# Optimization experiments

Hardware: AMD Instinct MI355X
Metric: run time of the kernel (lower is better)

The kernel has to match this reference:

```python
import math
import jax
import jax.numpy as jnp
from jax import lax
import numpy as np

D_MODEL = 2048
BATCH = 2
SEQ = 16384
DEPTH = 2

HEAD_DIM = 64
NSA_HEADS = 16
NSA_KV_HEADS = 2
NSA_HPG = NSA_HEADS // NSA_KV_HEADS
CMP_LEN = 32
CMP_STRIDE = 16
CMP_HIDDEN = 128
SLC_BLOCK = 64
N_SELECT = 16
NSA_WINDOW = 512
FORCE_BONUS = 1e4
SWA_HEADS = 16
SWA_KV_HEADS = 2
SWA_HPG = SWA_HEADS // SWA_KV_HEADS
SWA_WINDOW = 128
REL_BUCKETS = 32
REL_EXACT = 16
REL_MAX_DIST = 2048
PEER_HEADS = 8
PEER_NKEYS = 128
PEER_EXPERTS = PEER_NKEYS * PEER_NKEYS
PEER_QDIM = 256
PEER_TOPK = 16
PEER_CHUNK = 128

Q_BLOCK = 128
NEG = -1e30
RMS_EPS = 1e-6
NSA_Q_W = NSA_HEADS * HEAD_DIM
NSA_KV_W = NSA_KV_HEADS * HEAD_DIM
NSA_GATE_W = NSA_HEADS * 3
SWA_Q_W = SWA_HEADS * HEAD_DIM
SWA_KV_W = SWA_KV_HEADS * HEAD_DIM
MIX_WIDTH = NSA_Q_W + SWA_Q_W
PROJ_SPLITS = (NSA_Q_W, NSA_KV_W, NSA_KV_W, NSA_KV_W, NSA_KV_W, NSA_KV_W, NSA_KV_W, NSA_GATE_W, SWA_Q_W, SWA_KV_W, SWA_KV_W)
PROJ_WIDTH = sum(PROJ_SPLITS)
SLC_OFFSETS = (-1, 0, 1, 2, 3)
SLC_WEIGHTS = (1.0, 2.0, 2.0, 2.0, 1.0)


def rmsnorm(x, g):
    xf = x.astype(jnp.float32)
    y = xf * lax.rsqrt(jnp.mean(xf * xf, axis=-1, keepdims=True) + RMS_EPS)
    return (y * g.astype(jnp.float32)).astype(x.dtype)


def rel_bucket(dist):
    d = jnp.maximum(dist, 0)
    n_log = REL_BUCKETS - REL_EXACT
    large = REL_EXACT + (jnp.log(jnp.maximum(d, 1).astype(jnp.float32) / REL_EXACT)
                         / math.log(REL_MAX_DIST / REL_EXACT) * n_log).astype(jnp.int32)
    large = jnp.minimum(large, REL_BUCKETS - 1)
    return jnp.where(d < REL_EXACT, d, large)


def masked_softmax(logits, valid):
    p = jax.nn.softmax(jnp.where(valid, logits, NEG), axis=-1)
    return jnp.where(valid, p, 0.0)


def compress(k, pos, w1, w2):
    B, S, G, Dh = k.shape
    chunks = k.reshape(B, S // CMP_STRIDE, CMP_STRIDE, G, Dh)
    blocks = jnp.concatenate([chunks[:, :-1], chunks[:, 1:]], axis=2)
    blocks = blocks + pos[None, None, :, None, :]
    flat = jnp.moveaxis(blocks, 3, 2).reshape(B, blocks.shape[1], G, CMP_LEN * Dh)
    return jax.nn.gelu(flat @ w1) @ w2


def hybrid_mixer(xn, w_in, cmp_pos_k, cmp_w1_k, cmp_w2_k, cmp_pos_v, cmp_w1_v, cmp_w2_v,
                 sinks, rel_bias, w_out):
    B, S, _ = xn.shape
    f32 = jnp.float32
    GA, GB = NSA_KV_HEADS, SWA_KV_HEADS
    NS = S // SLC_BLOCK
    n_sel = min(N_SELECT, NS)
    scale = HEAD_DIM ** -0.5
    offs = [int(c) for c in np.cumsum(PROJ_SPLITS)[:-1]]
    (q_a, kc, vc, ks, vs, kw, vw, gate_a, q_b, k_b, v_b) = jnp.split(xn @ w_in, offs, axis=-1)

    q_a = q_a.reshape(B, S, GA, NSA_HPG, HEAD_DIM)
    q_b = q_b.reshape(B, S, GB, SWA_HPG, HEAD_DIM)
    gate_a = jax.nn.sigmoid(gate_a).reshape(B, S, GA, NSA_HPG, 3)
    kc_c = compress(kc.reshape(B, S, GA, HEAD_DIM), cmp_pos_k, cmp_w1_k, cmp_w2_k)
    vc_c = compress(vc.reshape(B, S, GA, HEAD_DIM), cmp_pos_v, cmp_w1_v, cmp_w2_v)
    n_cmp = kc_c.shape[1]
    cmp_end = jnp.arange(n_cmp) * CMP_STRIDE + CMP_LEN - 1
    ks_blk = ks.reshape(B, NS, SLC_BLOCK, GA, HEAD_DIM).transpose(0, 3, 1, 2, 4)
    vs_blk = vs.reshape(B, NS, SLC_BLOCK, GA, HEAD_DIM).transpose(0, 3, 1, 2, 4)
    pad_a = ((0, 0), (NSA_WINDOW, 0), (0, 0), (0, 0))
    kw_pad = jnp.pad(kw.reshape(B, S, GA, HEAD_DIM), pad_a)
    vw_pad = jnp.pad(vw.reshape(B, S, GA, HEAD_DIM), pad_a)
    pad_b = ((0, 0), (SWA_WINDOW, 0), (0, 0), (0, 0))
    kb_pad = jnp.pad(k_b.reshape(B, S, GB, HEAD_DIM), pad_b)
    vb_pad = jnp.pad(v_b.reshape(B, S, GB, HEAD_DIM), pad_b)

    bias_a = rel_bias[:, :NSA_HEADS].reshape(REL_BUCKETS, GA, NSA_HPG).astype(f32)
    bias_b = rel_bias[:, NSA_HEADS:].reshape(REL_BUCKETS, GB, SWA_HPG).astype(f32)
    sink = sinks.astype(f32).reshape(1, GB, SWA_HPG, 1, 1)
    b_idx = jnp.arange(B)[:, None, None, None]
    g_idx = jnp.arange(GA)[None, :, None, None]
    blk_ids = jnp.arange(NS)
    slc_tok = jnp.arange(SLC_BLOCK)

    def token_bias(table, dist):
        return table[rel_bucket(dist)].transpose(2, 3, 0, 1)

    def query_block(i):
        q0 = i * Q_BLOCK
        pos_q = q0 + jnp.arange(Q_BLOCK)
        qa = lax.dynamic_slice_in_dim(q_a, q0, Q_BLOCK, axis=1)
        dt = qa.dtype

        dist_c = pos_q[:, None] - cmp_end[None, :]
        lg_c = jnp.einsum('bqghd,bcgd->bghqc', qa, kc_c, preferred_element_type=f32) * scale
        p_cmp = masked_softmax(lg_c + token_bias(bias_a, dist_c), dist_c >= 0)
        o_cmp = jnp.einsum('bghqc,bcgd->bqghd', p_cmp.astype(dt), vc_c)

        imp = jnp.pad(p_cmp.sum(axis=2), ((0, 0), (0, 0), (0, 0), (1, 1)))
        imp_s = jnp.zeros(imp.shape[:-1] + (NS,), f32)
        for r, w in zip(SLC_OFFSETS, SLC_WEIGHTS):
            imp_s = imp_s + w * imp[..., r + 1: r + 2 + 4 * (NS - 1): 4]
        cb = pos_q[:, None] // SLC_BLOCK
        j = blk_ids[None, :]
        forced = (j == 0) | (j == cb) | (j == cb - 1)
        score = jnp.where(j > cb, NEG, imp_s + jnp.where(forced, FORCE_BONUS, 0.0))
        _, sel = lax.top_k(score, n_sel)
        ks_g = ks_blk[b_idx, g_idx, sel].reshape(B, GA, Q_BLOCK, n_sel * SLC_BLOCK, HEAD_DIM)
        vs_g = vs_blk[b_idx, g_idx, sel].reshape(B, GA, Q_BLOCK, n_sel * SLC_BLOCK, HEAD_DIM)
        kpos = (sel[..., None] * SLC_BLOCK + slc_tok).reshape(B, GA, Q_BLOCK, n_sel * SLC_BLOCK)
        dist_s = pos_q[:, None] - kpos
        bias_s = jnp.moveaxis(bias_a[rel_bucket(dist_s), g_idx], -1, 2)
        lg_s = jnp.einsum('bqghd,bgqkd->bghqk', qa, ks_g, preferred_element_type=f32) * scale
        p_s = masked_softmax(lg_s + bias_s, (dist_s >= 0)[:, :, None])
        o_slc = jnp.einsum('bghqk,bgqkd->bqghd', p_s.astype(dt), vs_g)

        La = Q_BLOCK + NSA_WINDOW
        kwin = lax.dynamic_slice_in_dim(kw_pad, q0, La, axis=1)
        vwin = lax.dynamic_slice_in_dim(vw_pad, q0, La, axis=1)
        kpos_w = q0 - NSA_WINDOW + jnp.arange(La)
        dist_w = pos_q[:, None] - kpos_w[None, :]
        valid_w = (dist_w >= 0) & (dist_w < NSA_WINDOW) & (kpos_w[None, :] >= 0)
        lg_w = jnp.einsum('bqghd,blgd->bghql', qa, kwin, preferred_element_type=f32) * scale
        p_w = masked_softmax(lg_w + token_bias(bias_a, dist_w), valid_w)
        o_win = jnp.einsum('bghql,blgd->bqghd', p_w.astype(dt), vwin)

        g = lax.dynamic_slice_in_dim(gate_a, q0, Q_BLOCK, axis=1)
        o_a = g[..., 0:1] * o_cmp + g[..., 1:2] * o_slc + g[..., 2:3] * o_win

        qb = lax.dynamic_slice_in_dim(q_b, q0, Q_BLOCK, axis=1)
        Lb = Q_BLOCK + SWA_WINDOW
        kbw = lax.dynamic_slice_in_dim(kb_pad, q0, Lb, axis=1)
        vbw = lax.dynamic_slice_in_dim(vb_pad, q0, Lb, axis=1)
        kpos_b = q0 - SWA_WINDOW + jnp.arange(Lb)
        dist_b = pos_q[:, None] - kpos_b[None, :]
        valid_b = (dist_b >= 0) & (dist_b < SWA_WINDOW) & (kpos_b[None, :] >= 0)
        lg_b = jnp.einsum('bqghd,blgd->bghql', qb, kbw, preferred_element_type=f32) * scale
        lg_b = jnp.where(valid_b, lg_b + token_bias(bias_b, dist_b), NEG)
        m = jnp.maximum(lg_b.max(axis=-1, keepdims=True), sink)
        e = jnp.exp(lg_b - m)
        p_b = e / (e.sum(axis=-1, keepdims=True) + jnp.exp(sink - m))
        o_b = jnp.einsum('bghql,blgd->bqghd', p_b.astype(dt), vbw)

        return jnp.concatenate([o_a.reshape(B, Q_BLOCK, NSA_Q_W),
                                o_b.reshape(B, Q_BLOCK, SWA_Q_W)], axis=-1)

    out = lax.map(query_block, jnp.arange(S // Q_BLOCK))
    out = out.transpose(1, 0, 2, 3).reshape(B, S, MIX_WIDTH)
    return out @ w_out


def peer(xn, wq, subkeys, u, v):
    B, S, D = xn.shape
    T = B * S
    xt = xn.reshape(T, D)
    q = (xt @ wq).reshape(T, PEER_HEADS, 2, PEER_QDIM // 2).astype(jnp.float32)
    s1 = jnp.einsum('thd,nd->thn', q[:, :, 0], subkeys[0].astype(jnp.float32))
    s2 = jnp.einsum('thd,nd->thn', q[:, :, 1], subkeys[1].astype(jnp.float32))
    v1, i1 = lax.top_k(s1, PEER_TOPK)
    v2, i2 = lax.top_k(s2, PEER_TOPK)
    cand = (v1[..., :, None] + v2[..., None, :]).reshape(T, PEER_HEADS, PEER_TOPK * PEER_TOPK)
    sc, ci = lax.top_k(cand, PEER_TOPK)
    e1 = jnp.take_along_axis(i1, ci // PEER_TOPK, axis=-1)
    e2 = jnp.take_along_axis(i2, ci % PEER_TOPK, axis=-1)
    idx = e1 * PEER_NKEYS + e2
    gate = jax.nn.softmax(sc, axis=-1).astype(xn.dtype)
    n_ch = T // PEER_CHUNK

    def chunk(args):
        xc, ic, gc = args
        h = jax.nn.gelu(jnp.einsum('cd,chkd->chk', xc, u[ic]))
        return jnp.einsum('chk,chkd->cd', gc * h, v[ic])

    out = lax.map(chunk, (xt.reshape(n_ch, PEER_CHUNK, D),
                          idx.reshape(n_ch, PEER_CHUNK, PEER_HEADS, PEER_TOPK),
                          gate.reshape(n_ch, PEER_CHUNK, PEER_HEADS, PEER_TOPK)))
    return out.reshape(B, S, D)


def setup_inputs(seed: int = 0) -> dict:
    key = jax.random.key(seed)
    ks = jax.random.split(key, 18)

    def nrm(k, shape, s):
        return jax.random.normal(k, shape, jnp.float32) * s

    return {
        'x': nrm(ks[0], (BATCH, SEQ, D_MODEL), 1.0),
        'attn_norm': 1.0 + nrm(ks[1], (DEPTH, D_MODEL), 0.02),
        'w_in': nrm(ks[2], (DEPTH, D_MODEL, PROJ_WIDTH), D_MODEL ** -0.5),
        'cmp_pos_k': nrm(ks[3], (DEPTH, CMP_LEN, HEAD_DIM), 0.1),
        'cmp_w1_k': nrm(ks[4], (DEPTH, CMP_LEN * HEAD_DIM, CMP_HIDDEN), (CMP_LEN * HEAD_DIM) ** -0.5),
        'cmp_w2_k': nrm(ks[5], (DEPTH, CMP_HIDDEN, HEAD_DIM), CMP_HIDDEN ** -0.5),
        'cmp_pos_v': nrm(ks[6], (DEPTH, CMP_LEN, HEAD_DIM), 0.1),
        'cmp_w1_v': nrm(ks[7], (DEPTH, CMP_LEN * HEAD_DIM, CMP_HIDDEN), (CMP_LEN * HEAD_DIM) ** -0.5),
        'cmp_w2_v': nrm(ks[8], (DEPTH, CMP_HIDDEN, HEAD_DIM), CMP_HIDDEN ** -0.5),
        'sinks': nrm(ks[9], (DEPTH, SWA_HEADS), 0.5),
        'w_out': nrm(ks[10], (DEPTH, MIX_WIDTH, D_MODEL), MIX_WIDTH ** -0.5),
        'ffn_norm': 1.0 + nrm(ks[11], (DEPTH, D_MODEL), 0.02),
        'peer_wq': nrm(ks[12], (DEPTH, D_MODEL, PEER_HEADS * PEER_QDIM), D_MODEL ** -0.5),
# ... rest of the reference not shown
```

## Files before the change

### kernel.hip

```cpp
#include <hip/hip_runtime.h>
#include <cstdio>
#include <cstdint>
__device__ __forceinline__ int opaque_tid() { int t = threadIdx.x; asm volatile("" : "+v"(t)); return t; }
namespace pg8 {
#define PG8_LAS __attribute__((address_space(3)))
typedef unsigned short bf16_t;
typedef short bf16x8 __attribute__((ext_vector_type(8)));
typedef float f32x4 __attribute__((ext_vector_type(4)));
typedef unsigned u32x4 __attribute__((ext_vector_type(4)));
constexpr int BM = 256, BK = 64, HALF = 128, HTB = HALF * BK * 2  , STAGE_BYTES = 8 * HTB, NXCD = 8, WGM = 8;

__host__ __device__ __forceinline__ int lds_byte(int r, int c) { const int st = (r >> 4) * 2 + (c >> 5), rr = r & 15, cc = c & 31, ob = rr * 64 + cc * 2; return st * 1024 + (ob ^ (((ob >> 9) & 1) << 5)); }
__host__ __device__ __forceinline__ void stage_rc(int b, int& R, int& C) { const int st = b / 1024, sb = b % 1024, swz = sb ^ (((sb >> 9) & 1) << 5); R = (st >> 1) * 16 + swz / 64; C = (st & 1) * 32 + (swz % 64) / 2; }
__host__ __device__ __forceinline__ int perm32(int rho) { const int n = rho >> 4, i = rho & 15; return 8 * (i >> 2) + 4 * n + (i & 3); }

struct Unit { int pm, pn; };
struct Gemm { const bf16_t* A; const bf16_t* Bt; int M, N, K; };

struct StaticOrder {
    int nM, nN, nwg, G, c;
    __host__ __device__ void init(int M, int N, int G_, int c_) { nM = M / BM; nN = N / BM; nwg = nM * nN; G = G_; c = c_; }
    __host__ __device__ bool next(int i, Unit& u) const {
        const long L = (long)i * G + c; if (L >= nwg) return false;
        int wgid = (int)L; { const int q = nwg / NXCD, r = nwg % NXCD, xcd = wgid % NXCD, off = wgid / NXCD; wgid = (xcd < r ? xcd * (q + 1) : r * (q + 1) + (xcd - r) * q) + off; }
// ... 755 lines not shown
                }
#pragma unroll
                for (int grp = 0; grp < 4; ++grp) {
                    float wa = 2.f * (s[4 * grp] + s[4 * grp + 1] + s[4 * grp + 2]) + s[4 * grp + 3], wb = s[4 * grp + 3];
                    wa = sum8_dpp(wa); wb = sum8_dpp(wb);
                    const int j = t * 8 + 2 * grp + hi;
                    if (h == 0) {
                        (void)__hip_atomic_fetch_add(imp + ql * 257 + j, wa, __ATOMIC_RELAXED, __HIP_MEMORY_SCOPE_WORKGROUP);
                        (void)__hip_atomic_fetch_add(imp + ql * 257 + j + 1, wb, __ATOMIC_RELAXED, __HIP_MEMORY_SCOPE_WORKGROUP);
                    }
                }
                pv32r(s, vf, o0, o1);
#pragma unroll
                for (int kk = 0; kk < 4; ++kk) kc[kk] = kn[kk];
            }
#pragma unroll
            for (int r = 0; r < 16; ++r) { olds[c * 65 + crow(r, hi)] = gt0 * o0[r]; olds[c * 65 + 32 + crow(r, hi)] = gt0 * o1[r]; }
        }
        LDS_WAIT();
        {
            const int tq = lane >> 4, sub = lane & 15;
            const int qp = q0 + tq, cb = qp >> 6;
            float v[16];
#pragma unroll
            for (int i = 0; i < 16; ++i) { const int j = sub + 16 * i; v[i] = (j >= 1 && j <= cb - 2) ? imp[tq * 257 + j] : -1.f; }
            int n = (cb < 2 ? cb : 2) + 1;
            if (sub == 0) {
                sel[tq * 16 + 0] = 0;
                if (cb >= 1) sel[tq * 16 + n - 1] = cb;
                if (cb >= 2) sel[tq * 16 + 1] = cb - 1;
            }
#pragma unroll 1
            for (int k = 0; k < 13; ++k) {
                float bv = v[0]; int bj = sub;
#pragma unroll
                for (int i = 1; i < 16; ++i) { if (v[i] > bv) { bv = v[i]; bj = sub + 16 * i; } }
                { const float ov = DPPF(bv, 0xB1); const int oj = DPPI(bj, 0xB1); if (ov > bv || (ov == bv && oj < bj)) { bv = ov; bj = oj; } }
                { const float ov = DPPF(bv, 0x4E); const int oj = DPPI(bj, 0x4E); if (ov > bv || (ov == bv && oj < bj)) { bv = ov; bj = oj; } }
                { const float ov = DPPF(bv, 0x141); const int oj = DPPI(bj, 0x141); if (ov > bv || (ov == bv && oj < bj)) { bv = ov; bj = oj; } }
                { const float ov = DPPF(bv, 0x140); const int oj = DPPI(bj, 0x140); if (ov > bv || (ov == bv && oj < bj)) { bv = ov; bj = oj; } }
                if (bv >= 0.f) {
                    if (sub == 0) sel[tq * 16 + n] = bj;
                    n += 1;
#pragma unroll
                    for (int i = 0; i < 16; ++i) { if (bj == sub + 16 * i) v[i] = -1.f; }
                }
            }
            if (sub == 0) nsel[tq] = n;
        }
        LDS_WAIT();
        {
            const int hh = lane & 15, qd = lane >> 4, hd = hh & 7;
            const LAS float* bias_s = bias + (g * 8 + hd) * 32;
            const float b31s = bias_s[31];

#pragma unroll 1
            for (int qi = 0; qi < 4; ++qi) {
                const int qp = q0 + qi;
                const bf16_t* pr = Pb + (size_t)qp * NP;
                bf16x8 qf[2];
#pragma unroll
                for (int kk = 0; kk < 2; ++kk) qf[kk] = *(const bf16x8*)(pr + C_QA + (g * 8 + hd) * 64 + kk * 32 + qd * 8);
                float qs2 = sumsq8(qf[0]) + sumsq8(qf[1]); qs2 += __shfl_xor(qs2, 16); qs2 += __shfl_xor(qs2, 32);
                const float m = sqrtf(qs2) * knS + bmaxA; float l = 0.f;
                const bool lowc = hh < 8;
                const bf16x8 zero8 = {0, 0, 0, 0, 0, 0, 0, 0};
                bf16x8 qlo[2], qhi[2];
#pragma unroll
                for (int kk = 0; kk < 2; ++kk) { qlo[kk] = lowc ? qf[kk] : zero8; qhi[kk] = lowc ? zero8 : qf[kk]; }
                const int hs = hh >> 3;
                f32x4 o[4];
#pragma unroll
                for (int dt = 0; dt < 4; ++dt) o[dt] = (f32x4){0.f, 0.f, 0.f, 0.f};
                const int ns = __builtin_amdgcn_readfirstlane(nsel[qi]);
                int jb = __builtin_amdgcn_readfirstlane(sel[qi * 16]);
                bf16x8 ka[4][2];
#pragma unroll
                for (int t = 0; t < 4; ++t)
#pragma unroll
                    for (int kk = 0; kk < 2; ++kk) ka[t][kk] = *(const bf16x8*)(ksf + (size_t)jb * 4096 + ((t * 2 + kk) * 64 + lane) * 8);
#pragma unroll 1
                for (int k = 0; k < ns; ++k) {
                    bf16x8 va[2][4], kn[4][2];
#pragma unroll
                    for (int j = 0; j < 2; ++j)
#pragma unroll
                        for (int dt = 0; dt < 4; ++dt) va[j][dt] = *(const bf16x8*)(vst + (size_t)jb * 4096 + ((j * 4 + dt) * 64 + lane) * 8);
                    const int jn = __builtin_amdgcn_readfirstlane(sel[qi * 16 + (k + 1 < ns ? k + 1 : k)]);
#pragma unroll
                    for (int t = 0; t < 4; ++t)
#pragma unroll
                        for (int kk = 0; kk < 2; ++kk) kn[t][kk] = *(const bf16x8*)(ksf + (size_t)jn * 4096 + ((t * 2 + kk) * 64 + lane) * 8);
                    f32x4 s[2];
#pragma unroll
                    for (int u = 0; u < 2; ++u) {
                        s[u] = (f32x4){0.f, 0.f, 0.f, 0.f};
#pragma unroll
                        for (int kk = 0; kk < 2; ++kk) { s[u] = MFMA16(ka[2 * u][kk], qlo[kk], s[u]); s[u] = MFMA16(ka[2 * u + 1][kk], qhi[kk], s[u]); }
                    }
                    if (qp - (jb * 64 + 63) >= 1513) {
                        const float cst = b31s - m;
#pragma unroll
                        for (int u = 0; u < 2; ++u)
#pragma unroll
                            for (int r = 0; r < 4; ++r) s[u][r] = s[u][r] * SC2 + cst;
                    } else {
#pragma unroll
                        for (int u = 0; u < 2; ++u)
#pragma unroll
                            for (int r = 0; r < 4; ++r) {
                                const int dist = qp - (jb * 64 + 16 * (2 * u + hs) + 4 * qd + r);
                                const float bb = bias_s[rel_bucket(dist < 0 ? 0 : dist)];
                                s[u][r] = dist >= 0 ? s[u][r] * SC2 + (bb - m) : NEGF;
                            }
                    }
                    float sum = 0.f;
#pragma unroll
                    for (int u = 0; u < 2; ++u)
#pragma unroll
                        for (int r = 0; r < 4; ++r) { const float p = ex2(s[u][r]); s[u][r] = p; sum += p; }
                    l += sum;
                    {
                        const bf16x8 p8 = pack8(s[0][0], s[0][1], s[0][2], s[0][3], s[1][0], s[1][1], s[1][2], s[1][3]);
                        const bf16x8 plo = lowc ? p8 : zero8, phi = lowc ? zero8 : p8;
#pragma unroll
                        for (int dt = 0; dt < 4; ++dt) { o[dt] = MFMA16(va[0][dt], plo, o[dt]); o[dt] = MFMA16(va[1][dt], phi, o[dt]); }
                    }
                    jb = jn;
#pragma unroll
                    for (int t = 0; t < 4; ++t)
#pragma unroll
                        for (int kk = 0; kk < 2; ++kk) ka[t][kk] = kn[t][kk];
                }
                float lt = l + __shfl_xor(l, 16); lt += __shfl_xor(lt, 32); lt += __shfl_xor(lt, 8);
#pragma unroll
                for (int dt = 0; dt < 4; ++dt)
#pragma unroll
                    for (int r = 0; r < 4; ++r) o[dt][r] += __shfl_xor(o[dt][r], 8);
                const float gt1 = sigmoidf_(bf2f(Pb[(size_t)qp * NP + C_GATE + (g * 8 + hd) * 3 + 1]));
                const float inv = lt > 0.f ? gt1 / lt : 0.f;
                if (hh < 8) {
#pragma unroll
                    for (int dt = 0; dt < 4; ++dt)
#pragma unroll
                        for (int r = 0; r < 4; ++r) olds[(qi * 8 + hh) * 65 + 16 * dt + 4 * qd + r] += o[dt][r] * inv;
                }
            }
        }
        LDS_WAIT();
        {
            int lw = lane; asm volatile("" : "+v"(lw));
            const int c = lw & 31, hi = lw >> 5, h = c & 7, qpos = q0 + (c >> 3);
            const size_t mrow = (size_t)(b * S + qpos);
            const bf16_t* prow = P + mrow * NP;
            const float gt2 = sigmoidf_(bf2f(prow[C_GATE + (g * 8 + h) * 3 + 2]));
            bf16x8 qfw[4];
#pragma unroll
            for (int kk = 0; kk < 4; ++kk) qfw[kk] = *(const bf16x8*)(prow + C_QA + (g * 8 + h) * 64 + kk * 16 + hi * 8);
            float qnW; { float qn2 = sumsq8(qfw[0]) + sumsq8(qfw[1]) + sumsq8(qfw[2]) + sumsq8(qfw[3]); qn2 += __shfl_xor(qn2, 32); qnW = sqrtf(qn2); }
            float m = qnW * knW + bmaxA, l = 0.f;
            f32x16 o0, o1;
#pragma unroll
            for (int r = 0; r < 16; ++r) { o0[r] = 0.f; o1[r] = 0.f; }
            window_branch<512>(kwf, vwt, lw, qfw, lutW + h * LUTW_STRIDE + 32, q0, qpos, c, hi, m, l, o0, o1);
            const float lt = l + __shfl_xor(l, 32), inv = lt > 0.f ? gt2 / lt : 0.f;
            bf16_t* orow = O + mrow * D + (g * 8 + h) * 64;
#pragma unroll
            for (int dt = 0; dt < 2; ++dt)
#pragma unroll
                for (int q4 = 0; q4 < 4; ++q4) {
                    const f32x16& oo = dt ? o1 : o0;
                    const int d0 = dt * 32 + 8 * q4 + 4 * hi;
                    const float e0 = oo[4 * q4] * inv + olds[c * 65 + d0], e1 = oo[4 * q4 + 1] * inv + olds[c * 65 + d0 + 1];
                    const float e2 = oo[4 * q4 + 2] * inv + olds[c * 65 + d0 + 2], e3 = oo[4 * q4 + 3] * inv + olds[c * 65 + d0 + 3];
                    u32x2 w; w.x = pk2(e0, e1); w.y = pk2(e2, e3);
                    *(u32x2*)(orow + d0) = w;
                }
        }
        LDS_WAIT();
    }
}

DI unsigned ordf(float f) { const unsigned u = __builtin_bit_cast(unsigned, f); return (u & 0x80000000u) ? ~u : (u | 0x80000000u); }
DI float unordf(unsigned k) { const unsigned u = (k & 0x80000000u) ? (k & 0x7fffffffu) : ~k; return __builtin_bit_cast(float, u); }

DI void peer_half_topk(const bf16_t* qrow  , const bf16_t* subk  , int hi, int lane, LAS unsigned* ltop) {
    unsigned keys[64];
    asm volatile("" : "+v"(subk));
#pragma unroll
    for (int rt = 0; rt < 4; ++rt) {
        f32x16 acc;
#pragma unroll
        for (int r = 0; r < 16; ++r) acc[r] = 0.f;
#pragma unroll
        for (int kk = 0; kk < 8; ++kk) {
            const bf16x8 af = *(const bf16x8*)(subk + (size_t)(rt * 32) * 128 + kk * 16);
            const bf16x8 bf = *(const bf16x8*)(qrow + kk * 16);
            acc = MFMA32(af, bf, acc);
        }
#pragma unroll
        for (int r = 0; r < 16; ++r) { const int n = rt * 32 + crow(r, hi); keys[rt * 16 + r] = (ordf(acc[r]) & ~0x7Fu) | (unsigned)(127 - n); }
    }
#pragma unroll 1
    for (int k = 0; k < 16; ++k) {
        unsigned mx = keys[0];
#pragma unroll
        for (int i = 1; i < 64; ++i) mx = mx > keys[i] ? mx : keys[i];
        const unsigned om = (unsigned)__shfl_xor((int)mx, 32);
        mx = mx > om ? mx : om;
        ltop[k * 64 + lane] = mx;
#pragma unroll
        for (int i = 0; i < 64; ++i) keys[i] = keys[i] == mx ? 0u : keys[i];
    }
}

DI void phase_peer_select(const Args& a, int layer, LAS unsigned char* lds) {
    const int tid = opaque_tid(), lane = tid & 63, wave = tid >> 6;
    const int gw = blockIdx.x * 8 + wave, NGW = gridDim.x * 8;
    unsigned char* ws = a.ws;
    const bf16_t* Q2 = (const bf16_t*)(ws + WS_Q2);
    const bf16_t* subk = (const bf16_t*)(ws + WS_SUBK) + (size_t)layer * 2 * 128 * 128;
    int* IDX = (int*)(ws + WS_IDX);
    float* GATE = (float*)(ws + WS_GATE);
    LAS unsigned* lt1 = (LAS unsigned*)(lds + wave * 8192);
    LAS unsigned* lt2 = lt1 + 1024;
    const int c = lane & 31, hi = lane >> 5, tl = c >> 3, h = c & 7;
#pragma unroll 1
    for (int unit = gw; unit < M / 4; unit += NGW) {
        const size_t m = (size_t)unit * 4 + tl;
        const bf16_t* qrow = Q2 + m * D + h * 256 + hi * 8;
        peer_half_topk(qrow, subk + (size_t)c * 128 + hi * 8, hi, lane, lt1);
        peer_half_topk(qrow + 128, subk + 128 * 128 + (size_t)c * 128 + hi * 8, hi, lane, lt2);
        LDS_WAIT();
        unsigned t1[16], t2[16];
#pragma unroll
        for (int i = 0; i < 16; ++i) { t1[i] = lt1[i * 64 + lane]; t2[i] = lt2[i * 64 + lane]; }
        unsigned ck[16][16];
#pragma unroll
        for (int x = 0; x < 16; ++x)
#pragma unroll
            for (int y = 0; y < 16; ++y)
                if ((x + 1) * (y + 1) <= 16) ck[x][y] = (ordf(unordf(t1[x] & ~0x7Fu) + unordf(t2[y] & ~0x7Fu)) & ~0xFFu) | (unsigned)(255 - (x * 16 + y));
        const float scmax = unordf(ck[0][0] & ~0xFFu);
        int* ip = IDX + m * 128 + h * 16; float* gp = GATE + m * 128 + h * 16;
        float sum = 0.f;
#pragma unroll 1
        for (int k = 0; k < 16; ++k) {
            unsigned mx = 0u;
#pragma unroll
            for (int x = 0; x < 16; ++x)
#pragma unroll
                for (int y = 0; y < 16; ++y)
                    if ((x + 1) * (y + 1) <= 16) mx = mx > ck[x][y] ? mx : ck[x][y];
#pragma unroll
            for (int x = 0; x < 16; ++x)
#pragma unroll
                for (int y = 0; y < 16; ++y)
                    if ((x + 1) * (y + 1) <= 16) ck[x][y] = ck[x][y] == mx ? 0u : ck[x][y];
            const int ci = 255 - (int)(mx & 0xFFu);
            const int e = (int)(127u - (lt1[(ci >> 4) * 64 + lane] & 0x7Fu)) * 128 + (int)(127u - (lt2[(ci & 15) * 64 + lane] & 0x7Fu));
            const float ek = __expf(unordf(mx & ~0xFFu) - scmax);
            sum += ek;
            if (hi == 0) { ip[k] = e; gp[k] = ek; }
        }
        if (hi == 0) ((float*)(ws + WS_GSUM))[m * 8 + h] = 1.f / sum;
        LDS_WAIT();
    }
}

#define FP8_LO(w) __builtin_amdgcn_cvt_pk_f32_fp8((int)(w), false)
#define FP8_HI(w) __builtin_amdgcn_cvt_pk_f32_fp8((int)(w), true)
DI float dot16(const float (&x)[32], int o, const u32x4 w) {
    const f32x2 a0 = FP8_LO(w.x), a1 = FP8_HI(w.x), a2 = FP8_LO(w.y), a3 = FP8_HI(w.y), a4 = FP8_LO(w.z), a5 = FP8_HI(w.z), a6 = FP8_LO(w.w), a7 = FP8_HI(w.w);
    return (x[o + 0] * a0.x + x[o + 1] * a0.y + x[o + 2] * a1.x + x[o + 3] * a1.y) + (x[o + 4] * a2.x + x[o + 5] * a2.y + x[o + 6] * a3.x + x[o + 7] * a3.y)
         + (x[o + 8] * a4.x + x[o + 9] * a4.y + x[o + 10] * a5.x + x[o + 11] * a5.y) + (x[o + 12] * a6.x + x[o + 13] * a6.y + x[o + 14] * a7.x + x[o + 15] * a7.y);
}
DI float dot16p(const u32x4 xa, const u32x4 xb, const u32x4 w) {
    const f32x2 a0 = FP8_LO(w.x), a1 = FP8_HI(w.x), a2 = FP8_LO(w.y), a3 = FP8_HI(w.y), a4 = FP8_LO(w.z), a5 = FP8_HI(w.z), a6 = FP8_LO(w.w), a7 = FP8_HI(w.w);
    return (bflo(xa.x) * a0.x + bfhi(xa.x) * a0.y + bflo(xa.y) * a1.x + bfhi(xa.y) * a1.y) + (bflo(xa.z) * a2.x + bfhi(xa.z) * a2.y + bflo(xa.w) * a3.x + bfhi(xa.w) * a3.y)
         + (bflo(xb.x) * a4.x + bfhi(xb.x) * a4.y + bflo(xb.y) * a5.x + bfhi(xb.y) * a5.y) + (bflo(xb.z) * a6.x + bfhi(xb.z) * a6.y + bflo(xb.w) * a7.x + bfhi(xb.w) * a7.y);
}
DI void axpy16(float (&acc)[32], int o, float g, const u32x4 w) {
    const f32x2 a0 = FP8_LO(w.x), a1 = FP8_HI(w.x), a2 = FP8_LO(w.y), a3 = FP8_HI(w.y), a4 = FP8_LO(w.z), a5 = FP8_HI(w.z), a6 = FP8_LO(w.w), a7 = FP8_HI(w.w);
    acc[o + 0] += g * a0.x; acc[o + 1] += g * a0.y; acc[o + 2] += g * a1.x; acc[o + 3] += g * a1.y; acc[o + 4] += g * a2.x; acc[o + 5] += g * a2.y; acc[o + 6] += g * a3.x; acc[o + 7] += g * a3.y;
    acc[o + 8] += g * a4.x; acc[o + 9] += g * a4.y; acc[o + 10] += g * a5.x; acc[o + 11] += g * a5.y; acc[o + 12] += g * a6.x; acc[o + 13] += g * a6.y; acc[o + 14] += g * a7.x; acc[o + 15] += g * a7.y;
}
DI void gat_load8(const unsigned char* base, int idlo, int idhi, int g4, unsigned lo16, u32x4 (&buf)[8]) {
    const int ids = g4 < 16 ? idlo : idhi, e0 = (g4 & 15) * 4;
#pragma unroll
    for (int j = 0; j < 4; ++j) { const unsigned of = (unsigned)__shfl(ids, e0 + j) * (unsigned)D + lo16; buf[2 * j] = *(const u32x4*)(base + of); buf[2 * j + 1] = *(const u32x4*)(base + of + 1024u); }
}
DI float dots4(const u32x4 (&xp)[4], const u32x4 b0, const u32x4 b1, const u32x4 b2, const u32x4 b3, const u32x4 b4, const u32x4 b5, const u32x4 b6, const u32x4 b7, int lane) {
    const float d0 = dot16p(xp[0], xp[1], b0) + dot16p(xp[2], xp[3], b1); __builtin_amdgcn_sched_barrier(0);
    const float d1 = dot16p(xp[0], xp[1], b2) + dot16p(xp[2], xp[3], b3); __builtin_amdgcn_sched_barrier(0);
    const float d2 = dot16p(xp[0], xp[1], b4) + dot16p(xp[2], xp[3], b5); __builtin_amdgcn_sched_barrier(0);
    const float d3 = dot16p(xp[0], xp[1], b6) + dot16p(xp[2], xp[3], b7); __builtin_amdgcn_sched_barrier(0);
    const bool p1 = lane & 1, p2 = lane & 2;
    const float b0s = (p1 ? d1 : d0) + __shfl_xor(p1 ? d0 : d1, 1);
    const float b1s = (p1 ? d3 : d2) + __shfl_xor(p1 ? d2 : d3, 1);
    float cs = (p2 ? b1s : b0s) + __shfl_xor(p2 ? b0s : b1s, 2);
    cs += __shfl_xor(cs, 4); cs += __shfl_xor(cs, 8); cs += __shfl_xor(cs, 16); cs += __shfl_xor(cs, 32);
    return cs;
}
DI void phase_peer_u(const Args& a, int layer) {
    const int tid = opaque_tid(), lane = tid & 63, wave = tid >> 6;
    const int gw = blockIdx.x * 8 + wave, NGW = gridDim.x * 8;
    unsigned char* ws = a.ws;
    const bf16_t* XN = (const bf16_t*)(ws + WS_XN);
    const unsigned char* U = ws + WS_U + (size_t)layer * NEXP * D;
    const unsigned lo16 = (unsigned)lane * 16u;
    const int* IDX = (const int*)(ws + WS_IDX);
    float* GATE = (float*)(ws + WS_GATE);
    const float* GSUM = (const float*)(ws + WS_GSUM);
    int m = gw;
    if (m < M) {
        int idA = IDX[(size_t)m * 128 + lane], idB = IDX[(size_t)m * 128 + 64 + lane];
        u32x4 xp[4];
#pragma unroll
        for (int q = 0; q < 4; ++q) xp[q] = *(const u32x4*)(XN + (size_t)m * D + (q >> 1) * 1024 + lane * 16 + (q & 1) * 8);
        u32x4 cur[8];
        gat_load8(U, idA, idB, 0, lo16, cur);
#pragma unroll 1
        for (; m < M; m += NGW) {
            const int mn = m + NGW < M ? m + NGW : m;
            const int idAn = IDX[(size_t)mn * 128 + lane], idBn = IDX[(size_t)mn * 128 + 64 + lane];
            u32x4 xpn[4];
#pragma unroll
            for (int q = 0; q < 4; ++q) xpn[q] = *(const u32x4*)(XN + (size_t)mn * D + (q >> 1) * 1024 + lane * 16 + (q & 1) * 8);
            const float glA = GATE[(size_t)m * 128 + lane] * GSUM[(size_t)m * 8 + (lane >> 4)] * (1.f / V_SCALE);
            const float glB = GATE[(size_t)m * 128 + 64 + lane] * GSUM[(size_t)m * 8 + 4 + (lane >> 4)] * (1.f / V_SCALE);
            float ghA = 0.f, ghB = 0.f;
            const float rstdu = __builtin_bit_cast(float, __builtin_amdgcn_readfirstlane(__builtin_bit_cast(int, rsqrtf(wave_sum(lane < 32 ? ((const float*)(ws + WS_RSS))[((size_t)layer * M + m) * 32 + lane] : 0.f) * (1.f / D) + 1e-6f) * (1.f / U_SCALE))));
#pragma unroll 1
            for (int g4 = 0; g4 < 32; ++g4) {
                u32x4 nxt[8];
                if (g4 < 31) gat_load8(U, idA, idB, g4 + 1, lo16, nxt); else gat_load8(U, idAn, idBn, 0, lo16, nxt);
                const float c0 = dots4(xp, cur[0], cur[1], cur[2], cur[3], cur[4], cur[5], cur[6], cur[7], lane);
                const float hv = gelu_tanh(c0 * rstdu);
                const bool mine = (lane >> 2) == (g4 & 15);
                if (g4 < 16) ghA = mine ? hv * glA : ghA; else ghB = mine ? hv * glB : ghB;
#pragma unroll
                for (int j = 0; j < 8; ++j) cur[j] = nxt[j];
            }
            GATE[(size_t)m * 128 + lane] = ghA; GATE[(size_t)m * 128 + 64 + lane] = ghB;
            idA = idAn; idB = idBn;
#pragma unroll
            for (int q = 0; q < 4; ++q) xp[q] = xpn[q];
        }
    }
}
DI void gat_loadh(const unsigned char* base, int idlo, int idhi, int g8, unsigned lo16, u32x4 (&buf)[8]) {
    const int ids = g8 < 8 ? idlo : idhi, e0 = (g8 & 7) * 8;
#pragma unroll
    for (int j = 0; j < 8; ++j) buf[j] = *(const u32x4*)(base + ((unsigned)__shfl(ids, e0 + j) * (unsigned)D + lo16));
}
DI void axpy16h(float (&acc)[16], float g, const u32x4 w) {
    const f32x2 a0 = FP8_LO(w.x), a1 = FP8_HI(w.x), a2 = FP8_LO(w.y), a3 = FP8_HI(w.y), a4 = FP8_LO(w.z), a5 = FP8_HI(w.z), a6 = FP8_LO(w.w), a7 = FP8_HI(w.w);
    acc[0] += g * a0.x; acc[1] += g * a0.y; acc[2] += g * a1.x; acc[3] += g * a1.y; acc[4] += g * a2.x; acc[5] += g * a2.y; acc[6] += g * a3.x; acc[7] += g * a3.y;
    acc[8] += g * a4.x; acc[9] += g * a4.y; acc[10] += g * a5.x; acc[11] += g * a5.y; acc[12] += g * a6.x; acc[13] += g * a6.y; acc[14] += g * a7.x; acc[15] += g * a7.y;
}
DI void phase_peer_v(const Args& a, int layer, int ci) {
    const int tid = opaque_tid(), lane = tid & 63, wave = tid >> 6;
    const int gw = blockIdx.x * 8 + wave, NGW = gridDim.x * 8;
    unsigned char* ws = a.ws;
    const unsigned char* V = ws + WS_V + (size_t)layer * NEXP * D + ci * 1024;
    const unsigned lo16 = (unsigned)lane * 16u;
    const int* IDX = (const int*)(ws + WS_IDX);
    const float* GH = (const float*)(ws + WS_GATE);
    int m = gw;
    if (m < M) {
        int idA = IDX[(size_t)m * 128 + lane], idB = IDX[(size_t)m * 128 + 64 + lane];
        u32x4 cur[8];
        gat_loadh(V, idA, idB, 0, lo16, cur);
#pragma unroll 1
        for (; m < M; m += NGW) {
            const int mn = m + NGW < M ? m + NGW : m;
            const int idAn = IDX[(size_t)mn * 128 + lane], idBn = IDX[(size_t)mn * 128 + 64 + lane];
            const float ghA = GH[(size_t)m * 128 + lane], ghB = GH[(size_t)m * 128 + 64 + lane];
            float acc[16];
#pragma unroll
            for (int i = 0; i < 16; ++i) acc[i] = 0.f;
#pragma unroll 1
            for (int g8 = 0; g8 < 16; ++g8) {
                u32x4 nxt[8];
                if (g8 < 15) gat_loadh(V, idA, idB, g8 + 1, lo16, nxt); else gat_loadh(V, idAn, idBn, 0, lo16, nxt);
                const float ghs = g8 < 8 ? ghA : ghB;
#pragma unroll
                for (int j = 0; j < 8; ++j) { const float gv = __shfl(ghs, (g8 & 7) * 8 + j); axpy16h(acc, gv, cur[j]); if (j & 1) __builtin_amdgcn_sched_barrier(0); }
#pragma unroll
                for (int j = 0; j < 8; ++j) cur[j] = nxt[j];
            }
            idA = idAn; idB = idBn;
            float* hrow = a.out + (size_t)m * D;
            const int col = ci * 1024 + lane * 16;
            float ss = 0.f;
#pragma unroll
            for (int q = 0; q < 4; ++q) { const f32x4 h = *(const f32x4*)(hrow + col + 4 * q);
                acc[4 * q] += h.x; acc[4 * q + 1] += h.y; acc[4 * q + 2] += h.z; acc[4 * q + 3] += h.w; }
            if (ci == 0) {
#pragma unroll
                for (int q = 0; q < 4; ++q) { f32x4 h; h.x = acc[4 * q]; h.y = acc[4 * q + 1]; h.z = acc[4 * q + 2]; h.w = acc[4 * q + 3]; *(f32x4*)(hrow + col + 4 * q) = h; }
            } else {
                f32x4 ho[4];
#pragma unroll
                for (int q = 0; q < 4; ++q) { ho[q] = *(const f32x4*)(hrow + lane * 16 + 4 * q); ss += (ho[q].x * ho[q].x + ho[q].y * ho[q].y) + (ho[q].z * ho[q].z + ho[q].w * ho[q].w); }
#pragma unroll
                for (int i = 0; i < 16; ++i) ss += acc[i] * acc[i];
                const float rstd = rsqrtf(wave_sum(ss) * (1.f / D) + 1e-6f);
                const float* gn = layer + 1 < NLAYER ? a.attn_norm + (size_t)(layer + 1) * D : a.final_norm;
                asm volatile("" : "+s"(gn));
                bf16_t* xrow = (bf16_t*)(ws + WS_XN) + (size_t)m * D;
#pragma unroll
                for (int q = 0; q < 4; ++q) {
                    const f32x4 g0 = *(const f32x4*)(gn + lane * 16 + 4 * q), g1 = *(const f32x4*)(gn + col + 4 * q);
                    f32x4 h1; h1.x = acc[4 * q]; h1.y = acc[4 * q + 1]; h1.z = acc[4 * q + 2]; h1.w = acc[4 * q + 3];
                    const f32x4 y0 = ho[q] * rstd * g0, y1 = h1 * rstd * g1;
                    if (layer + 1 < NLAYER) {
                        *(f32x4*)(hrow + col + 4 * q) = h1;
                        u32x2 w0; w0.x = pk2(y0.x, y0.y); w0.y = pk2(y0.z, y0.w); *(u32x2*)(xrow + lane * 16 + 4 * q) = w0;
                        u32x2 w1; w1.x = pk2(y1.x, y1.y); w1.y = pk2(y1.z, y1.w); *(u32x2*)(xrow + col + 4 * q) = w1;
                    } else { *(f32x4*)(hrow + lane * 16 + 4 * q) = y0; *(f32x4*)(hrow + col + 4 * q) = y1; }
                }
            }
        }
    }
}

constexpr size_t WS_BAR = 95 * MiB;
#define XB_TMO      128
#define XB_XCNT(j)  (256  + 64 * (j))
#define XB_XSUB(j)  (1280 + 64 * (j))
#define XB_XGEN(j)  (2304 + 64 * (j))
#define XB_TOP      3328
#define XB_TOPGEN   3392
#define XCD_BAR_WORDS 3456
#define XB_SPIN_CAP (1u << 18)

__device__ __forceinline__ unsigned xb_ld(unsigned* p)              { return __hip_atomic_load(p, __ATOMIC_RELAXED, __HIP_MEMORY_SCOPE_AGENT); }
__device__ __forceinline__ unsigned xb_add(unsigned* p, unsigned v) { return __hip_atomic_fetch_add(p, v, __ATOMIC_RELAXED, __HIP_MEMORY_SCOPE_AGENT); }
__device__ __forceinline__ unsigned xb_xcc_id() { return (unsigned)__builtin_amdgcn_s_getreg((3 << 11) | 20) & 0xFu; }
#define XB_SPIN(cond, bar) do { unsigned _sp = 0; while (cond) { __builtin_amdgcn_s_sleep(1); \
    if ((++_sp & 255u) == 0u) { if (xb_ld(&(bar)[XB_TMO])) break; if (_sp > XB_SPIN_CAP) { atomicAdd(&(bar)[XB_TMO], 1u); break; } } } } while (0)

struct XcdBarrier {
    unsigned* bar; unsigned x;
    volatile LAS unsigned* st;
};

__device__ __forceinline__ XcdBarrier xcd_barrier_post(unsigned* bar, volatile LAS unsigned* st) {
    XcdBarrier b; b.bar = bar; b.x = xb_xcc_id(); b.st = st;
    if (threadIdx.x == 0) (void)xb_add(&bar[XB_XCNT(b.x)], 1u);
    return b;
}
__device__ __forceinline__ void xcd_barrier_complete(unsigned* bar, unsigned x, unsigned& nloc, unsigned& nx) {
    const unsigned G = gridDim.x * gridDim.y * gridDim.z;
    unsigned sum, cnt, mine, sp = 0u;
    for (;;) {
        sum = 0u; cnt = 0u; mine = 0u;
#pragma unroll
        for (unsigned j = 0; j < 16; ++j) { const unsigned c = xb_ld(&bar[XB_XCNT(j)]); sum += c; cnt += (c > 0u) ? 1u : 0u; mine = (j == x) ? c : mine; }
        if (sum == G) break;
        __builtin_amdgcn_s_sleep(1);
        if ((++sp & 255u) == 0u) { if (xb_ld(&bar[XB_TMO])) break; if (sp > XB_SPIN_CAP) { atomicAdd(&bar[XB_TMO], 1u); break; } }
    }
    nloc = mine > 0u ? mine : 1u; nx = cnt > 0u ? cnt : 1u;
}

__device__ __forceinline__ void xcd_barrier(const XcdBarrier& b) {
    asm volatile("s_waitcnt vmcnt(0)" ::: "memory");
    __syncthreads();
    if (threadIdx.x == 0) {
        unsigned* bar = b.bar;
        __builtin_amdgcn_s_waitcnt(0);
        unsigned nloc = b.st[0], nx = b.st[1];
        if (nloc == 0u) { xcd_barrier_complete(bar, b.x, nloc, nx); b.st[0] = nloc; b.st[1] = nx; }
        const unsigned old = xb_add(&bar[XB_XSUB(b.x)], 1u);
        const unsigned gen = old / nloc;
        if (old + 1u == (gen + 1u) * nloc) {
            __builtin_amdgcn_fence(__ATOMIC_RELEASE, "agent");
            asm volatile("s_waitcnt vmcnt(0)" ::: "memory");
            const unsigned og = xb_add(&bar[XB_TOP], 1u);
            const unsigned tg = og / nx;
            if (og + 1u == (tg + 1u) * nx) xb_add(&bar[XB_TOPGEN], 1u);
            else XB_SPIN(xb_ld(&bar[XB_TOPGEN]) == tg, bar);
            __builtin_amdgcn_fence(__ATOMIC_ACQUIRE, "agent");
            xb_add(&bar[XB_XGEN(b.x)], 1u);
            asm volatile("s_waitcnt vmcnt(0)" ::: "memory");
        } else {
            XB_SPIN(xb_ld(&bar[XB_XGEN(b.x)]) == gen, bar);
            __builtin_amdgcn_fence(__ATOMIC_ACQUIRE, "agent");
            asm volatile("s_waitcnt vmcnt(0)" ::: "memory");
        }
    }
    __syncthreads();
}

constexpr int NPHASE = 24, PH_PER_LAYER = 11;
template <int KIND>
DI void run_phase(const Args& a, int layer, LAS unsigned char* lds, int aux = 0) {
    unsigned char* ws = a.ws;
    if constexpr (KIND == 0) { phase_prologue(a, lds); phase_rms_bf16(a.x, a.attn_norm, (bf16_t*)(ws + WS_XN)); }
    if constexpr (KIND == 1) phase_rms_bf16(layer == 0 ? a.x : a.out, a.attn_norm + (size_t)layer * D, (bf16_t*)(ws + WS_XN));
    if constexpr (KIND == 2 || KIND == 7) {
        const bool inproj = KIND == 2;
        const int N = inproj ? C_GATE : D, ldw = inproj ? NP : D;
        pg8::Gemm g{(const bf16_t*)(ws + WS_XN), (const bf16_t*)(ws + (inproj ? WS_WIN : WS_WQ)) + (size_t)layer * ldw * D, M, N, D};
        pg8::StaticOrder So; So.init(M, N, (int)gridDim.x, (int)blockIdx.x);
        EpiBf16RS E{(bf16_t*)(ws + (inproj ? WS_P : WS_Q2)), ldw, inproj ? nullptr : (const float*)(ws + WS_RSS) + (size_t)layer * M * 32};
        pg8::gemm_phase<EpiBf16RS, pg8::StaticOrder, true, true>(lds, g, So, E);
    }
    if constexpr (KIND == 3) phase_prep(a, layer, lds);
    if constexpr (KIND == 4) phase_attn(a, layer, lds);
    if constexpr (KIND == 5) {
        pg8::Gemm g{(const bf16_t*)(ws + WS_O), (const bf16_t*)(ws + WS_WOUT) + (size_t)layer * D * D, M, D, D};
        pg8::StaticOrder So; So.init(M, D, (int)gridDim.x, (int)blockIdx.x);
        EpiResid E{layer == 0 ? a.x : a.out, a.out, D, (bf16_t*)(ws + WS_XN), (float*)(ws + WS_RSS) + (size_t)layer * M * 32};
        pg8::gemm_phase<EpiResid, pg8::StaticOrder, true, true>(lds, g, So, E);
    }
    if constexpr (KIND == 6) phase_rms_bf16(a.out, a.ffn_norm + (size_t)layer * D, (bf16_t*)(ws + WS_XN));
    if constexpr (KIND == 8) phase_peer_select(a, layer, lds);
    if constexpr (KIND == 9) phase_peer_u(a, layer);
    if constexpr (KIND == 14) phase_peer_v(a, layer, aux);
    if constexpr (KIND == 10) phase_rms_final(a.out, a.final_norm);
}

#ifndef MK_PER_PHASE
#define MK_PER_PHASE 0
#endif

#if MK_PER_PHASE
template <int KIND>
__global__ void __launch_bounds__(NTHREADS, 2) k_phase(Args a, int layer) {
    extern __shared__ __attribute__((aligned(16))) unsigned char lds_raw[];
    run_phase<KIND>(a, layer, (LAS unsigned char*)lds_raw);
}
template <int KIND> static void launch_phase(const Args& a, int layer, int grid, hipStream_t stream) {
    static bool attr = false;
    if (!attr) { (void)hipFuncSetAttribute((const void*)k_phase<KIND>, hipFuncAttributeMaxDynamicSharedMemorySize, LDS_BYTES); attr = true; }
    hipLaunchKernelGGL(k_phase<KIND>, dim3(grid), dim3(NTHREADS), LDS_BYTES, stream, a, layer);
}
#else
__global__ void __launch_bounds__(NTHREADS, 2) hybrid_fwd(Args a) {
    extern __shared__ __attribute__((aligned(16))) unsigned char lds_raw[];
    LAS unsigned char* lds = (LAS unsigned char*)lds_raw;
    volatile LAS unsigned* bst = (volatile LAS unsigned*)(lds + LDS_BYTES - 16);
    if (threadIdx.x < 4) bst[threadIdx.x] = 0u;
    __syncthreads();
    const XcdBarrier xbar = xcd_barrier_post((unsigned*)(a.ws + WS_BAR), bst);
    bool first_seam = true;
#pragma unroll 1
    for (int ph = a.ph_lo; ph < a.ph_hi; ++ph) {
        if (ph == NPHASE - 1 || ph == 1 + PH_PER_LAYER || ph == 1 || ph == 6 || ph == 6 + PH_PER_LAYER) continue;
        if (ph == 0) run_phase<0>(a, 0, lds);
        else if (ph == NPHASE - 1) run_phase<10>(a, 0, lds);
        else {
            const int layer = (ph - 1) / PH_PER_LAYER, k = (ph - 1) % PH_PER_LAYER;
            if (k == 0) run_phase<1>(a, layer, lds);
            else if (k == 1) run_phase<2>(a, layer, lds);
            else if (k == 2) run_phase<3>(a, layer, lds);
            else if (k == 3) run_phase<4>(a, layer, lds);
            else if (k == 4) run_phase<5>(a, layer, lds);
            else if (k == 5) run_phase<6>(a, layer, lds);
            else if (k == 6) run_phase<7>(a, layer, lds);
            else if (k == 7) run_phase<8>(a, layer, lds);
            else if (k == 8) run_phase<9>(a, layer, lds);
            else run_phase<14>(a, layer, lds, k - 9);
        }
        if (ph + 1 < a.ph_hi) { if (first_seam) { cg::this_grid().sync(); first_seam = false; } else xcd_barrier(xbar); }
    }
}
#endif

extern "C" void kernel_launch(void* const* d_in, const int* in_sizes, int n_in, void* d_out, int out_size, void* d_ws, size_t ws_size, hipStream_t stream) {
    static int grid = 0;
    if (grid == 0) {
        if (n_in != 18 || out_size != M * D || ws_size < WS_END) { fprintf(stderr, "kernel_launch: unexpected shapes (n_in %d, out %d, ws %zu)\n", n_in, out_size, ws_size); grid = -1; return; }
        int dev = 0, cus = 0;
        if (hipGetDevice(&dev) != hipSuccess || hipDeviceGetAttribute(&cus, hipDeviceAttributeMultiprocessorCount, dev) != hipSuccess) { grid = -1; return; }
#if !MK_PER_PHASE
        if (hipFuncSetAttribute((const void*)hybrid_fwd, hipFuncAttributeMaxDynamicSharedMemorySize, LDS_BYTES) != hipSuccess) { fprintf(stderr, "kernel_launch: hipFuncSetAttribute failed\n"); grid = -1; return; }
        int per_cu = 0;
        if (hipOccupancyMaxActiveBlocksPerMultiprocessor(&per_cu, (const void*)hybrid_fwd, NTHREADS, LDS_BYTES) != hipSuccess || per_cu < 1) fprintf(stderr, "kernel_launch: occupancy query says %d\n", per_cu);
        (void)hipGetLastError();
#endif
        grid = cus;
    }
    if (grid < 0) return;
    Args a{};
    a.x = (const float*)d_in[0]; a.attn_norm = (const float*)d_in[1]; a.w_in = (const float*)d_in[2]; a.cmp_pos_k = (const float*)d_in[3];
    a.cmp_w1_k = (const float*)d_in[4]; a.cmp_w2_k = (const float*)d_in[5]; a.cmp_pos_v = (const float*)d_in[6]; a.cmp_w1_v = (const float*)d_in[7];
    a.cmp_w2_v = (const float*)d_in[8]; a.sinks = (const float*)d_in[9]; a.w_out = (const float*)d_in[10]; a.ffn_norm = (const float*)d_in[11];
    a.peer_wq = (const float*)d_in[12]; a.peer_subkeys = (const float*)d_in[13]; a.peer_u = (const float*)d_in[14]; a.peer_v = (const float*)d_in[15];
    a.rel_bias = (const float*)d_in[16]; a.final_norm = (const float*)d_in[17];
    a.out = (float*)d_out; a.ws = (unsigned char*)d_ws;
    a.ph_lo = 0; a.ph_hi = NPHASE;
#if MK_PER_PHASE
    launch_phase<0>(a, 0, grid, stream);
    for (int l = 0; l < NLAYER; ++l) {
        launch_phase<2>(a, l, grid, stream); launch_phase<3>(a, l, grid, stream);
        launch_phase<4>(a, l, grid, stream); launch_phase<5>(a, l, grid, stream);
        launch_phase<7>(a, l, grid, stream); launch_phase<8>(a, l, grid, stream); launch_phase<9>(a, l, grid, stream); launch_phase<14>(a, l, grid, stream);
    }
#else
    (void)hipMemsetAsync((unsigned char*)d_ws + WS_BAR, 0, 16384, stream);
    void* args[] = {&a};
    const hipError_t e = hipLaunchCooperativeKernel((const void*)hybrid_fwd, dim3(grid), dim3(NTHREADS), args, LDS_BYTES, stream);
    if (e != hipSuccess) fprintf(stderr, "kernel_launch: cooperative launch failed: %s (grid %d)\n", hipGetErrorString(e), grid);
#endif
}
```

Before: 9.789 ms.

## Split PEER up-projection gather into two D-half phases with partial-dot buffer

The PEER U-gather/dot phase is split into two phases, each covering one 1024-column half of D. The first half writes partial dot products to a new workspace buffer, and the second adds them before applying the rstd scale, GELU and gate. Each pass gathers fewer bytes per expert row and holds half the activation registers, which should lower register pressure and shrink the per-phase working set, perhaps improving cache locality as in the existing two-phase V pass. The cost is an extra grid-wide barrier per layer, a partial-sum round trip through global memory, and reading the expert indices twice.

```diff
diff --git a/kernel.hip b/kernel.hip
--- a/kernel.hip
+++ b/kernel.hip
@@ -1081,50 +1081,69 @@
     cs += __shfl_xor(cs, 4); cs += __shfl_xor(cs, 8); cs += __shfl_xor(cs, 16); cs += __shfl_xor(cs, 32);
     return cs;
 }
-DI void phase_peer_u(const Args& a, int layer) {
+constexpr size_t WS_PD = 224 * MiB;
+DI void gat_loadhu(const unsigned char* base, int idlo, int idhi, int g8, unsigned lo16, u32x4 (&buf)[8]) {
+    const int ids = g8 < 8 ? idlo : idhi, e0 = (g8 & 7) * 8;
+#pragma unroll
+    for (int j = 0; j < 8; ++j) buf[j] = *(const u32x4*)(base + ((unsigned)__shfl(ids, e0 + j) * (unsigned)D + lo16));
+}
+DI float dots4h(const u32x4 xa, const u32x4 xb, const u32x4 b0, const u32x4 b1, const u32x4 b2, const u32x4 b3, int lane) {
+    const float d0 = dot16p(xa, xb, b0), d1 = dot16p(xa, xb, b1); __builtin_amdgcn_sched_barrier(0);
+    const float d2 = dot16p(xa, xb, b2), d3 = dot16p(xa, xb, b3); __builtin_amdgcn_sched_barrier(0);
+    const bool p1 = lane & 1, p2 = lane & 2;
+    const float b0s = (p1 ? d1 : d0) + __shfl_xor(p1 ? d0 : d1, 1);
+    const float b1s = (p1 ? d3 : d2) + __shfl_xor(p1 ? d2 : d3, 1);
+    float cs = (p2 ? b1s : b0s) + __shfl_xor(p2 ? b0s : b1s, 2);
+    cs += __shfl_xor(cs, 4); cs += __shfl_xor(cs, 8); cs += __shfl_xor(cs, 16); cs += __shfl_xor(cs, 32);
+    return cs;
+}
+DI void phase_peer_u(const Args& a, int layer, int ci) {
     const int tid = opaque_tid(), lane = tid & 63, wave = tid >> 6;
     const int gw = blockIdx.x * 8 + wave, NGW = gridDim.x * 8;
     unsigned char* ws = a.ws;
-    const bf16_t* XN = (const bf16_t*)(ws + WS_XN);
-    const unsigned char* U = ws + WS_U + (size_t)layer * NEXP * D;
+    const bf16_t* XN = (const bf16_t*)(ws + WS_XN) + ci * 1024 + lane * 16;
+    const unsigned char* U = ws + WS_U + (size_t)layer * NEXP * D + ci * 1024;
     const unsigned lo16 = (unsigned)lane * 16u;
     const int* IDX = (const int*)(ws + WS_IDX);
     float* GATE = (float*)(ws + WS_GATE);
+    float* PD = (float*)(ws + WS_PD);
     const float* GSUM = (const float*)(ws + WS_GSUM);
     int m = gw;
     if (m < M) {
         int idA = IDX[(size_t)m * 128 + lane], idB = IDX[(size_t)m * 128 + 64 + lane];
-        u32x4 xp[4];
-#pragma unroll
-        for (int q = 0; q < 4; ++q) xp[q] = *(const u32x4*)(XN + (size_t)m * D + (q >> 1) * 1024 + lane * 16 + (q & 1) * 8);
+        u32x4 xa = *(const u32x4*)(XN + (size_t)m * D), xb = *(const u32x4*)(XN + (size_t)m * D + 8);
         u32x4 cur[8];
-        gat_load8(U, idA, idB, 0, lo16, cur);
+        gat_loadhu(U, idA, idB, 0, lo16, cur);
 #pragma unroll 1
         for (; m < M; m += NGW) {
             const int mn = m + NGW < M ? m + NGW : m;
             const int idAn = IDX[(size_t)mn * 128 + lane], idBn = IDX[(size_t)mn * 128 + 64 + lane];
-            u32x4 xpn[4];
-#pragma unroll
-            for (int q = 0; q < 4; ++q) xpn[q] = *(const u32x4*)(XN + (size_t)mn * D + (q >> 1) * 1024 + lane * 16 + (q & 1) * 8);
-            const float glA = GATE[(size_t)m * 128 + lane] * GSUM[(size_t)m * 8 + (lane >> 4)] * (1.f / V_SCALE);
-            const float glB = GATE[(size_t)m * 128 + 64 + lane] * GSUM[(size_t)m * 8 + 4 + (lane >> 4)] * (1.f / V_SCALE);
-            float ghA = 0.f, ghB = 0.f;
-            const float rstdu = __builtin_bit_cast(float, __builtin_amdgcn_readfirstlane(__builtin_bit_cast(int, rsqrtf(wave_sum(lane < 32 ? ((const float*)(ws + WS_RSS))[((size_t)layer * M + m) * 32 + lane] : 0.f) * (1.f / D) + 1e-6f) * (1.f / U_SCALE))));
+            const u32x4 xan = *(const u32x4*)(XN + (size_t)mn * D), xbn = *(const u32x4*)(XN + (size_t)mn * D + 8);
+            float glA = 0.f, glB = 0.f, pdA = 0.f, pdB = 0.f, rstdu = 0.f;
+            if (ci == 1) {
+                glA = GATE[(size_t)m * 128 + lane] * GSUM[(size_t)m * 8 + (lane >> 4)] * (1.f / V_SCALE);
+                glB = GATE[(size_t)m * 128 + 64 + lane] * GSUM[(size_t)m * 8 + 4 + (lane >> 4)] * (1.f / V_SCALE);
+                pdA = PD[(size_t)m * 128 + lane]; pdB = PD[(size_t)m * 128 + 64 + lane];
+                rstdu = __builtin_bit_cast(float, __builtin_amdgcn_readfirstlane(__builtin_bit_cast(int, rsqrtf(wave_sum(lane < 32 ? ((const float*)(ws + WS_RSS))[((size_t)layer * M + m) * 32 + lane] : 0.f) * (1.f / D) + 1e-6f) * (1.f / U_SCALE))));
+            }
+            float rA = 0.f, rB = 0.f;
 #pragma unroll 1
-            for (int g4 = 0; g4 < 32; ++g4) {
+            for (int g8 = 0; g8 < 16; ++g8) {
                 u32x4 nxt[8];
-                if (g4 < 31) gat_load8(U, idA, idB, g4 + 1, lo16, nxt); else gat_load8(U, idAn, idBn, 0, lo16, nxt);
-                const float c0 = dots4(xp, cur[0], cur[1], cur[2], cur[3], cur[4], cur[5], cur[6], cur[7], lane);
-                const float hv = gelu_tanh(c0 * rstdu);
-                const bool mine = (lane >> 2) == (g4 & 15);
-                if (g4 < 16) ghA = mine ? hv * glA : ghA; else ghB = mine ? hv * glB : ghB;
+                if (g8 < 15) gat_loadhu(U, idA, idB, g8 + 1, lo16, nxt); else gat_loadhu(U, idAn, idBn, 0, lo16, nxt);
+                const float c0 = dots4h(xa, xb, cur[0], cur[1], cur[2], cur[3], lane);
+                const float c1 = dots4h(xa, xb, cur[4], cur[5], cur[6], cur[7], lane);
+                const int q4 = (g8 & 7) * 2;
+                const float cv = (lane >> 2) == q4 ? c0 : c1;
+                const bool mine = (lane >> 3) == (g8 & 7);
+                if (ci == 0) { if (g8 < 8) rA = mine ? cv : rA; else rB = mine ? cv : rB; }
+                else { if (g8 < 8) rA = mine ? gelu_tanh((cv + pdA) * rstdu) * glA : rA; else rB = mine ? gelu_tanh((cv + pdB) * rstdu) * glB : rB; }
 #pragma unroll
                 for (int j = 0; j < 8; ++j) cur[j] = nxt[j];
             }
-            GATE[(size_t)m * 128 + lane] = ghA; GATE[(size_t)m * 128 + 64 + lane] = ghB;
-            idA = idAn; idB = idBn;
-#pragma unroll
-            for (int q = 0; q < 4; ++q) xp[q] = xpn[q];
+            if (ci == 0) { PD[(size_t)m * 128 + lane] = rA; PD[(size_t)m * 128 + 64 + lane] = rB; }
+            else { GATE[(size_t)m * 128 + lane] = rA; GATE[(size_t)m * 128 + 64 + lane] = rB; }
+            idA = idAn; idB = idBn; xa = xan; xb = xbn;
         }
     }
 }
@@ -1274,7 +1293,7 @@
     __syncthreads();
 }
 
-constexpr int NPHASE = 24, PH_PER_LAYER = 11;
+constexpr int NPHASE = 26, PH_PER_LAYER = 12;
 template <int KIND>
 DI void run_phase(const Args& a, int layer, LAS unsigned char* lds, int aux = 0) {
     unsigned char* ws = a.ws;
@@ -1298,7 +1317,7 @@
     }
     if constexpr (KIND == 6) phase_rms_bf16(a.out, a.ffn_norm + (size_t)layer * D, (bf16_t*)(ws + WS_XN));
     if constexpr (KIND == 8) phase_peer_select(a, layer, lds);
-    if constexpr (KIND == 9) phase_peer_u(a, layer);
+    if constexpr (KIND == 9) phase_peer_u(a, layer, aux);
     if constexpr (KIND == 14) phase_peer_v(a, layer, aux);
     if constexpr (KIND == 10) phase_rms_final(a.out, a.final_norm);
 }
@@ -1342,8 +1361,8 @@
             else if (k == 5) run_phase<6>(a, layer, lds);
             else if (k == 6) run_phase<7>(a, layer, lds);
             else if (k == 7) run_phase<8>(a, layer, lds);
-            else if (k == 8) run_phase<9>(a, layer, lds);
-            else run_phase<14>(a, layer, lds, k - 9);
+            else if (k < 10) run_phase<9>(a, layer, lds, k - 8);
+            else run_phase<14>(a, layer, lds, k - 10);
         }
         if (ph + 1 < a.ph_hi) { if (first_seam) { cg::this_grid().sync(); first_seam = false; } else xcd_barrier(xbar); }
     }
```

Result: no change. 9.611 ms (-1.8%).
